# Kernel tuning notes

Measured on AMD Instinct MI355X. Metric: run time of the kernel, lower is better.

## Reference

```python
"""Hybrid decoder trunk: RWKV-7 time-mixing layers followed by MLA layers that share one latent K/V (YOCO-style),
each layer wrapped in a Conformer macaron pair of half-step SwiGLU FFNs, pre-RMSNorm, final RMSNorm.

Inputs:  x (BATCH, SEQ, D_MODEL) float32, positions (BATCH, SEQ) int32, plus all learned parameters.
Output:  (BATCH, SEQ, D_MODEL).
"""
import jax, jax.numpy as jnp
from jax import lax

D_MODEL = 1024
BATCH = 8
SEQ = 4096
DEPTH = 2

N_A_LAYERS = DEPTH // 2
N_B_LAYERS = DEPTH - N_A_LAYERS

RWKV_HEAD_SIZE = 64
RWKV_HEADS = D_MODEL // RWKV_HEAD_SIZE
DECAY_LORA = 64
AAA_LORA = 64
GATE_LORA = 128
GN_EPS = 64e-5

MLA_HEADS = 8
QK_NOPE_DIM = 128
QK_ROPE_DIM = 64
V_HEAD_DIM = 128
Q_LORA_RANK = 512
KV_LORA_RANK = 256
ROPE_THETA = 10000.0
Q_BLOCK = 128
MAX_POS_OFFSET = 2048

D_FF = 2816
RMS_EPS = 1e-6


def rmsnorm(x, g):
    xf = x.astype(jnp.float32)
    y = xf * lax.rsqrt(jnp.mean(xf * xf, axis=-1, keepdims=True) + RMS_EPS)
    return (y * g.astype(jnp.float32)).astype(x.dtype)


def swiglu(x, w_gate, w_up, w_down):
    return (jax.nn.silu(x @ w_gate) * (x @ w_up)) @ w_down


def rope_tables(positions):
    inv_freq = ROPE_THETA ** (-jnp.arange(0, QK_ROPE_DIM, 2, dtype=jnp.float32) / QK_ROPE_DIM)
    ang = positions.astype(jnp.float32)[..., None] * inv_freq
    return jnp.cos(ang), jnp.sin(ang)


def apply_rope(x, cos, sin):
    half = x.shape[-1] // 2
    xf = x.astype(jnp.float32)
    x1, x2 = xf[..., :half], xf[..., half:]
    return jnp.concatenate([x1 * cos - x2 * sin, x2 * cos + x1 * sin], axis=-1).astype(x.dtype)


def wkv7_scan(r, decay, k, v, kk, a):
    B, S, H, N = r.shape

    def step(state, inp):
        r_t, w_t, k_t, v_t, kk_t, a_t = inp
        sa = jnp.einsum("bhvk,bhk->bhv", state, kk_t)
        state = (state * w_t[:, :, None, :]
                 - sa[..., None] * (kk_t * a_t)[:, :, None, :]
                 + v_t[..., None] * k_t[:, :, None, :])
        y_t = jnp.einsum("bhvk,bhk->bhv", state, r_t)
        return state, y_t

    xs = tuple(jnp.moveaxis(t, 1, 0) for t in (r, decay, k, v, kk, a))
    state0 = jnp.zeros((B, H, N, N), jnp.float32)
    _, ys = lax.scan(step, state0, xs)
    return jnp.moveaxis(ys, 0, 1)


def rwkv7_time_mix(x, mix, w_r, w_k, w_v, w_o, w0, w1, w2, a0, a1, a2, g1, g2, k_k, k_a, r_k, gn_w, gn_b):
    B, S, D = x.shape
    H, N = RWKV_HEADS, RWKV_HEAD_SIZE
    f32 = jnp.float32
    xx = jnp.pad(x, ((0, 0), (1, 0), (0, 0)))[:, :-1] - x
    xr, xw, xk, xv, xa, xg = (x + xx * mix[i] for i in range(6))
    r = xr @ w_r
    k = xk @ w_k
    v = xv @ w_v
    w_log = -jax.nn.softplus(-(w0 + jnp.tanh(xw @ w1) @ w2).astype(f32)) - 0.5
    decay = jnp.exp(-jnp.exp(w_log))
    a = jax.nn.sigmoid((a0 + (xa @ a1) @ a2).astype(f32))
    g = jax.nn.sigmoid(xg @ g1) @ g2
    kk = (k * k_k).astype(f32).reshape(B, S, H, N)
    kk = kk * lax.rsqrt(jnp.maximum(jnp.sum(kk * kk, axis=-1, keepdims=True), 1e-24))
    k = k.astype(f32) * (1.0 + (a - 1.0) * k_a.astype(f32))
    heads = lambda t: t.astype(f32).reshape(B, S, H, N)
    rh, kh, vh = heads(r), heads(k), heads(v)
    y = wkv7_scan(rh, heads(decay), kh, vh, kk, heads(a))
    mu = jnp.mean(y, axis=-1, keepdims=True)
    var = jnp.mean(jnp.square(y - mu), axis=-1, keepdims=True)
    yn = ((y - mu) * lax.rsqrt(var + GN_EPS)).reshape(B, S, D) * gn_w.astype(f32) + gn_b.astype(f32)
    bonus = jnp.sum(rh * kh * r_k.astype(f32), axis=-1, keepdims=True) * vh
    out = (yn + bonus.reshape(B, S, D)).astype(x.dtype) * g
    return out @ w_o


def mla_shared_kv(h, kv_norm_g, w_dkv, kv_latent_g, w_ukv, cos, sin):
    B, S, _ = h.shape
    ckv = rmsnorm(h, kv_norm_g) @ w_dkv
    c, k_rope = ckv[..., :KV_LORA_RANK], ckv[..., KV_LORA_RANK:]
    c = rmsnorm(c, kv_latent_g)
    kv = (c @ w_ukv).reshape(B, S, MLA_HEADS, QK_NOPE_DIM + V_HEAD_DIM)
    k_nope, v = kv[..., :QK_NOPE_DIM], kv[..., QK_NOPE_DIM:]
    k_rope = apply_rope(k_rope, cos, sin)
    return k_nope, k_rope, v


def mla_attention(x, w_dq, q_latent_g, w_uq, w_o, k_nope, k_rope, v, cos, sin):
    B, S, _ = x.shape
    q = (rmsnorm(x @ w_dq, q_latent_g) @ w_uq).reshape(B, S, MLA_HEADS, QK_NOPE_DIM + QK_ROPE_DIM)
    q_nope = q[..., :QK_NOPE_DIM]
    q_rope = apply_rope(q[..., QK_NOPE_DIM:], cos[:, :, None, :], sin[:, :, None, :])
    scale = (QK_NOPE_DIM + QK_ROPE_DIM) ** -0.5
    outs = []
    for start in range(0, S, Q_BLOCK):
        end = start + Q_BLOCK
        s = (jnp.einsum("bqhd,bkhd->bhqk", q_nope[:, start:end], k_nope[:, :end])
             + jnp.einsum("bqhd,bkd->bhqk", q_rope[:, start:end], k_rope[:, :end]))
        s = s.astype(jnp.float32) * scale
        mask = (start + jnp.arange(Q_BLOCK))[:, None] >= jnp.arange(end)[None, :]
        p = jax.nn.softmax(jnp.where(mask, s, -1e30), axis=-1).astype(v.dtype)
        outs.append(jnp.einsum("bhqk,bkhd->bqhd", p, v[:, :end]))
    o = jnp.concatenate(outs, axis=1).reshape(B, S, MLA_HEADS * V_HEAD_DIM)
    return o @ w_o


def setup_inputs(seed: int = 0) -> dict:
    key = jax.random.key(seed)
    k = jax.random.split(key, 40)
    f32 = jnp.float32
    D, H, N = D_MODEL, RWKV_HEADS, RWKV_HEAD_SIZE
    na, nb = N_A_LAYERS, N_B_LAYERS
    nrm = lambda i, shape, scale: jax.random.normal(k[i], shape, f32) * scale
    x = nrm(0, (BATCH, SEQ, D), 1.0)
    positions = (jnp.arange(SEQ, dtype=jnp.int32)[None, :]
                 + jax.random.randint(k[1], (BATCH, 1), 0, MAX_POS_OFFSET, dtype=jnp.int32))
    return {
        "x": x,
        "positions": positions,
        "norm_g": 1.0 + nrm(2, (DEPTH, 3, D), 0.02),
        "ffn_w_gate": nrm(3, (DEPTH, 2, D, D_FF), D ** -0.5),
        "ffn_w_up": nrm(4, (DEPTH, 2, D, D_FF), D ** -0.5),
        "ffn_w_down": nrm(5, (DEPTH, 2, D_FF, D), D_FF ** -0.5),
        "rwkv_mix": jax.random.uniform(k[6], (na, 6, D), f32),
        "rwkv_w_r": nrm(7, (na, D, D), D ** -0.5),
        "rwkv_w_k": nrm(8, (na, D, D), D ** -0.5),
        "rwkv_w_v": nrm(9, (na, D, D), D ** -0.5),
        "rwkv_w_o": nrm(10, (na, D, D), D ** -0.5),
        "rwkv_w0": jax.random.uniform(k[11], (na, D), f32, -3.0, 0.5),
        "rwkv_w1": nrm(12, (na, D, DECAY_LORA), D ** -0.5),
        "rwkv_w2": nrm(13, (na, DECAY_LORA, D), 0.1 * DECAY_LORA ** -0.5),
        "rwkv_a0": nrm(14, (na, D), 0.1),
        "rwkv_a1": nrm(15, (na, D, AAA_LORA), D ** -0.5),
        "rwkv_a2": nrm(16, (na, AAA_LORA, D), 0.1 * AAA_LORA ** -0.5),
        "rwkv_g1": nrm(17, (na, D, GATE_LORA), D ** -0.5),
        "rwkv_g2": nrm(18, (na, GATE_LORA, D), GATE_LORA ** -0.5),
        "rwkv_k_k": 0.85 + nrm(19, (na, D), 0.05),
        "rwkv_k_a": 1.0 + nrm(20, (na, D), 0.05),
        "rwkv_r_k": nrm(21, (na, H, N), 0.1),
        "rwkv_gn_w": 1.0 + nrm(22, (na, D), 0.02),
        "rwkv_gn_b": nrm(23, (na, D), 0.02),
        "kv_norm_g": 1.0 + nrm(24, (D,), 0.02),
        "mla_w_dkv": nrm(25, (D, KV_LORA_RANK + QK_ROPE_DIM), D ** -0.5),
        "mla_kv_latent_g": 1.0 + nrm(26, (KV_LORA_RANK,), 0.02),
        "mla_w_ukv": nrm(27, (KV_LORA_RANK, MLA_HEADS * (QK_NOPE_DIM + V_HEAD_DIM)), KV_LORA_RANK ** -0.5),
        "mla_w_dq": nrm(28, (nb, D, Q_LORA_RANK), D ** -0.5),
        "mla_q_latent_g": 1.0 + nrm(29, (nb, Q_LORA_RANK), 0.02),
        "mla_w_uq": nrm(30, (nb, Q_LORA_RANK, MLA_HEADS * (QK_NOPE_DIM + QK_ROPE_DIM)), Q_LORA_RANK ** -0.5),
        "mla_w_o": nrm(31, (nb, MLA_HEADS * V_HEAD_DIM, D), (MLA_HEADS * V_HEAD_DIM) ** -0.5),
        "final_norm_g": 1.0 + nrm(32, (D,), 0.02),
    }


def reference(x, positions, norm_g, ffn_w_gate, ffn_w_up, ffn_w_down,
              rwkv_mix, rwkv_w_r, rwkv_w_k, rwkv_w_v, rwkv_w_o, rwkv_w0, rwkv_w1, rwkv_w2,
              rwkv_a0, rwkv_a1, rwkv_a2, rwkv_g1, rwkv_g2, rwkv_k_k, rwkv_k_a, rwkv_r_k,
              rwkv_gn_w, rwkv_gn_b, kv_norm_g, mla_w_dkv, mla_kv_latent_g, mla_w_ukv,
              mla_w_dq, mla_q_latent_g, mla_w_uq, mla_w_o, final_norm_g):
    cos, sin = rope_tables(positions)
    h = x
    shared_kv = None
    for layer in range(DEPTH):
        if layer == N_A_LAYERS:
            shared_kv = mla_shared_kv(h, kv_norm_g, mla_w_dkv, mla_kv_latent_g, mla_w_ukv, cos, sin)
        h = h + 0.5 * swiglu(rmsnorm(h, norm_g[layer, 0]),
                             ffn_w_gate[layer, 0], ffn_w_up[layer, 0], ffn_w_down[layer, 0])
        hn = rmsnorm(h, norm_g[layer, 1])
        if layer < N_A_LAYERS:
            i = layer
            h = h + rwkv7_time_mix(hn, rwkv_mix[i], rwkv_w_r[i], rwkv_w_k[i], rwkv_w_v[i], rwkv_w_o[i],
                                   rwkv_w0[i], rwkv_w1[i], rwkv_w2[i], rwkv_a0[i], rwkv_a1[i], rwkv_a2[i],
                                   rwkv_g1[i], rwkv_g2[i], rwkv_k_k[i], rwkv_k_a[i], rwkv_r_k[i],
                                   rwkv_gn_w[i], rwkv_gn_b[i])
        else:
            j = layer - N_A_LAYERS
            k_nope, k_rope, v = shared_kv
            h = h + mla_attention(hn, mla_w_dq[j], mla_q_latent_g[j], mla_w_uq[j], mla_w_o[j],
                                  k_nope, k_rope, v, cos, sin)
        h = h + 0.5 * swiglu(rmsnorm(h, norm_g[layer, 2]),
                             ffn_w_gate[layer, 1], ffn_w_up[layer, 1], ffn_w_down[layer, 1])
    return rmsnorm(h, final_norm_g)
```

## Files before the change

### kernel.hip

```cpp
#include <hip/hip_runtime.h>
#include <hip/hip_cooperative_groups.h>
#include <cstdio>
#include <cstdint>
namespace cg = cooperative_groups;

#define LAS __attribute__((address_space(3)))
typedef unsigned short bf16_t;
typedef short bf16x8 __attribute__((ext_vector_type(8)));
typedef float f32x4 __attribute__((ext_vector_type(4)));
typedef float f32x16 __attribute__((ext_vector_type(16)));
typedef unsigned u32x4 __attribute__((ext_vector_type(4)));
typedef unsigned u32x2 __attribute__((ext_vector_type(2)));
typedef float f32x2 __attribute__((ext_vector_type(2)));

constexpr int T = 32768, D = 1024, FF = 2816, SEQ = 4096, NB = 8;
constexpr float RMS_EPS = 1e-6f, GN_EPS = 64e-5f;
constexpr float LOG2E = 1.4426950408889634f;
constexpr float QSCALE = 0.07216878364870322f * 1.4426950408889634f;

constexpr size_t MiB = 1u << 20;
constexpr size_t WS_SLOTH = MiB / 2;
constexpr size_t WS_SLOTC = WS_SLOTH + 2 * MiB;
constexpr size_t WS_SLOTQ = WS_SLOTC + MiB / 2;
constexpr size_t WS_W = 4 * MiB;
// ... 471 lines not shown
            else { if (kb >= 2) tr_item(a.in[18], D, 64 * (kb - 2), nc, nullptr, nullptr, 0, Bt, 256, 32 * nb, 64 * kb, scr, lane); else zero_item(Bt, 256, 32 * nb, 64 * kb, lane); }
            continue; }
        r -= I_LU;
        if (r < 2 * I_KN) { const int q = r / I_KN; r -= q * I_KN; const int kb = r / 32, nb = r % 32;
            const int n0 = 32 * nb, sc = (n0 >> 7) * 256 + (n0 & 127) + q * 128;
            tr_item(a.in[27], 2048, 64 * kb, sc, a.in[26], nullptr, 64 * kb, (bf16_t*)(ws + (q ? W_VT : W_KN)), 256, n0, 64 * kb, scr, lane); continue; }
        r -= 2 * I_KN;
        if (r < I_DQ) { const int kb = r / 16, nb = r % 16;
            tr_item(a.in[28], 512, 64 * kb, 32 * nb, norm_g + (1 * 3 + 1) * D, nullptr, 64 * kb, (bf16_t*)(ws + W_DQ), D, 32 * nb, 64 * kb, scr, lane); continue; }
        r -= I_DQ;
        if (r < I_UQ) { const int kb = r / 48, nb = r % 48; int sc;
            if (nb < 32) { const int n0 = 32 * nb; sc = (n0 >> 7) * 192 + (n0 & 127); }
            else { const int t2 = (nb - 32) >> 3, jj = (nb - 32) & 7, half = jj >> 2, hh = jj & 3; sc = (4 * t2 + hh) * 192 + 128 + 32 * half; }
            tr_item(a.in[30], 1536, 64 * kb, sc, a.in[29], nullptr, 64 * kb, (bf16_t*)(ws + W_UQ), 512, 32 * nb, 64 * kb, scr, lane); continue; }
        r -= I_UQ;
        { const int kb = r / 32, nb = r % 32; tr_item(a.in[31], D, 64 * kb, 32 * nb, nullptr, nullptr, 0, (bf16_t*)(ws + W_MO), D, 32 * nb, 64 * kb, scr, lane); }
    }
    const float* x = a.in[0]; bf16_t* hb = (bf16_t*)(ws + A_HB); float* slotsH = (float*)(ws + WS_SLOTH);
    for (int m = gw; m < T; m += NGW) {
        const f32x4* xr = (const f32x4*)(x + (size_t)m * D) + lane; float ss = 0.f;
#pragma unroll
        for (int j = 0; j < 4; ++j) { const f32x4 v = xr[64 * j]; ss += (v[0] * v[0] + v[1] * v[1]) + (v[2] * v[2] + v[3] * v[3]);
            u32x2 w; w.x = cvt_pk_bf16(v[0], v[1]); w.y = cvt_pk_bf16(v[2], v[3]); *((u32x2*)(hb + (size_t)m * D) + lane + 64 * j) = w; }
        ss = wave_sum(ss);
        if (lane < 16) slotsH[(size_t)m * 16 + lane] = lane == 0 ? ss : 0.f;
    }
    float* cosT = (float*)(ws + A_COS); float* sinT = (float*)(ws + A_SIN);
    for (int i = (F.vcu * 512 + tid); i < T * 32; i += F.G * 512) {
        const int tok = i >> 5, j = i & 31;
        const float inv = exp2f(-(float)j * (13.287712379549449f / 32.0f));
        const float ang = (float)a.pos[tok] * inv;
        const double rev = (double)ang * 0.15915494309189535; const float fr = (float)(rev - floor(rev));
        cosT[i] = __builtin_amdgcn_cosf(fr); sinT[i] = __builtin_amdgcn_sinf(fr);
    }
}

__device__ __forceinline__ void p_premix(const Ctx& F, const Args& a) {
    const float* h = a.out; const float* g = a.in[2] + 1 * D; const float* mix = a.in[6];
    bf16_t* X1 = (bf16_t*)(a.ws + A_X1); bf16_t* XK = (bf16_t*)(a.ws + A_XK); bf16_t* XV = (bf16_t*)(a.ws + A_XV);
    const int tid = fresh_tid(F.wave), lane = tid & 63, wave = __builtin_amdgcn_readfirstlane(tid >> 6);
    const int gw = F.vcu * 8 + wave, NGW = F.G * 8;
    for (int ch = gw; ch < T / 16; ch += NGW) {
        const int t0 = ch * 16;
        f32x4 prev[4], gv[4];
#pragma unroll
        for (int j = 0; j < 4; ++j) gv[j] = *((const f32x4*)g + lane + 64 * j);
        if ((t0 & (SEQ - 1)) == 0) {
#pragma unroll
            for (int j = 0; j < 4; ++j) prev[j] = (f32x4){0.f, 0.f, 0.f, 0.f};
        } else {
            float ss = 0.f;
#pragma unroll
            for (int j = 0; j < 4; ++j) { prev[j] = *((const f32x4*)(h + (size_t)(t0 - 1) * D) + lane + 64 * j); ss += (prev[j][0] * prev[j][0] + prev[j][1] * prev[j][1]) + (prev[j][2] * prev[j][2] + prev[j][3] * prev[j][3]); }
            const float rs = __builtin_amdgcn_rsqf(wave_sum(ss) * (1.0f / 1024.0f) + RMS_EPS);
#pragma unroll
            for (int j = 0; j < 4; ++j) prev[j] = prev[j] * rs * gv[j];
        }
        for (int t = t0; t < t0 + 16; ++t) {
            f32x4 cur[4]; float ss = 0.f;
#pragma unroll
            for (int j = 0; j < 4; ++j) { cur[j] = *((const f32x4*)(h + (size_t)t * D) + lane + 64 * j); ss += (cur[j][0] * cur[j][0] + cur[j][1] * cur[j][1]) + (cur[j][2] * cur[j][2] + cur[j][3] * cur[j][3]); }
            const float rs = __builtin_amdgcn_rsqf(wave_sum(ss) * (1.0f / 1024.0f) + RMS_EPS);
#pragma unroll
            for (int j = 0; j < 4; ++j) {
                const f32x4 hn = cur[j] * rs * gv[j]; const f32x4 xx = prev[j] - hn; prev[j] = hn;
                const f32x4 mr = *((const f32x4*)(mix + 0 * D) + lane + 64 * j), mk = *((const f32x4*)(mix + 2 * D) + lane + 64 * j), mv = *((const f32x4*)(mix + 3 * D) + lane + 64 * j);
                const f32x4 xr = hn + xx * mr, xk = hn + xx * mk, xv = hn + xx * mv;
                u32x2 w;
                w.x = cvt_pk_bf16(xr[0], xr[1]); w.y = cvt_pk_bf16(xr[2], xr[3]); *((u32x2*)(X1 + (size_t)t * 2048) + lane + 64 * j) = w;
                w.x = cvt_pk_bf16(xx[0], xx[1]); w.y = cvt_pk_bf16(xx[2], xx[3]); *((u32x2*)(X1 + (size_t)t * 2048 + 1024) + lane + 64 * j) = w;
                w.x = cvt_pk_bf16(xk[0], xk[1]); w.y = cvt_pk_bf16(xk[2], xk[3]); *((u32x2*)(XK + (size_t)t * D) + lane + 64 * j) = w;
                w.x = cvt_pk_bf16(xv[0], xv[1]); w.y = cvt_pk_bf16(xv[2], xv[3]); *((u32x2*)(XV + (size_t)t * D) + lane + 64 * j) = w;
            }
        }
    }
}

constexpr int TC = 32;
__device__ __forceinline__ void p_scan(const Ctx& F, const Args& a) {
    const bf16_t* Rb = (const bf16_t*)(a.ws + A_R); const bf16_t* Kb = (const bf16_t*)(a.ws + A_KK); const bf16_t* Vb = (const bf16_t*)(a.ws + A_VV);
    const bf16_t* Eb = (const bf16_t*)(a.ws + A_E); const bf16_t* Ab = (const bf16_t*)(a.ws + A_AA); bf16_t* Gb = (bf16_t*)(a.ws + A_G);
    const float* k_k = a.in[19]; const float* k_a = a.in[20]; const float* r_k = a.in[21]; const float* gn_w = a.in[22]; const float* gn_b = a.in[23];
    LAS float* sR = (LAS float*)(F.lds); LAS float* sW = sR + TC * 64; LAS float* sK = sW + TC * 64; LAS float* sV = sK + TC * 64;
    LAS float* sKK = sV + TC * 64; LAS float* sKA = sKK + TC * 64; LAS float* sY = sKA + TC * 64; LAS float* sBo = sY + TC * 64;
    const int tid = fresh_tid(F.wave), lane = tid & 63, wave = __builtin_amdgcn_readfirstlane(tid >> 6);
    const int irow = wave * 8 + (lane >> 3), kseg = (lane & 7) * 8;
    const int ptt = tid >> 4, pc = (tid & 15) * 4;
    for (int unit0 = F.vcu; unit0 < 2 * NB * 16; unit0 += F.G) {
        const int unit = unit0 & 127; const bool shadow = unit0 >= 128;
        const int b = unit >> 4, hd = unit & 15; const int cbase = hd * 64;
        float S[8];
#pragma unroll
        for (int j = 0; j < 8; ++j) S[j] = 0.f;
        const f32x4 kkv = *(const f32x4*)(k_k + cbase + pc), kav = *(const f32x4*)(k_a + cbase + pc), rkv = *(const f32x4*)(r_k + cbase + pc);
        const f32x4 gw = *(const f32x4*)(gn_w + cbase + pc), gb = *(const f32x4*)(gn_b + cbase + pc);
        for (int c0 = 0; c0 < SEQ; c0 += TC) {
            const size_t gidx = (size_t)(b * SEQ + c0 + ptt) * D + cbase + pc;
            {
                const f32x4 r = unpack4(*(const u32x2*)(Rb + gidx)), k = unpack4(*(const u32x2*)(Kb + gidx)), v = unpack4(*(const u32x2*)(Vb + gidx));
                const f32x4 e = unpack4(*(const u32x2*)(Eb + gidx)), aa = unpack4(*(const u32x2*)(Ab + gidx));
                f32x4 kk = k * kkv; float ss = (kk[0] * kk[0] + kk[1] * kk[1]) + (kk[2] * kk[2] + kk[3] * kk[3]); ss = red16(ss);
                kk = kk * __builtin_amdgcn_rsqf(fmaxf(ss, 1e-24f));
                const f32x4 kp = k * (1.0f + (aa - 1.0f) * kav);
                const f32x4 rk = r * kp * rkv; const float bo = red16((rk[0] + rk[1]) + (rk[2] + rk[3]));
                f32x4 w;
#pragma unroll
                for (int i = 0; i < 4; ++i) w[i] = __builtin_amdgcn_exp2f(-e[i] * LOG2E);
                const int o = ptt * 64 + pc;
                *(LAS f32x4*)(sR + o) = r; *(LAS f32x4*)(sW + o) = w; *(LAS f32x4*)(sK + o) = kp; *(LAS f32x4*)(sV + o) = v; *(LAS f32x4*)(sKK + o) = kk; *(LAS f32x4*)(sKA + o) = kk * aa;
                if ((tid & 15) == 0) sBo[ptt] = bo;
            }
            __syncthreads();
#pragma unroll 2
            for (int t = 0; t < TC; ++t) {
                const int o = t * 64 + kseg;
                const f32x4 kk0 = *(const LAS f32x4*)(sKK + o), kk1 = *(const LAS f32x4*)(sKK + o + 4);
                const f32x4 w0 = *(const LAS f32x4*)(sW + o), w1 = *(const LAS f32x4*)(sW + o + 4);
                const f32x4 ka0 = *(const LAS f32x4*)(sKA + o), ka1 = *(const LAS f32x4*)(sKA + o + 4);
                const f32x4 kp0 = *(const LAS f32x4*)(sK + o), kp1 = *(const LAS f32x4*)(sK + o + 4);
                const f32x4 r0 = *(const LAS f32x4*)(sR + o), r1 = *(const LAS f32x4*)(sR + o + 4);
                const float vv = sV[t * 64 + irow];
                float sa = ((S[0] * kk0[0] + S[1] * kk0[1]) + (S[2] * kk0[2] + S[3] * kk0[3])) + ((S[4] * kk1[0] + S[5] * kk1[1]) + (S[6] * kk1[2] + S[7] * kk1[3]));
                sa = red8(sa);
#pragma unroll
                for (int j = 0; j < 4; ++j) { S[j] = S[j] * w0[j] + (vv * kp0[j] - sa * ka0[j]); S[4 + j] = S[4 + j] * w1[j] + (vv * kp1[j] - sa * ka1[j]); }
                float y = ((S[0] * r0[0] + S[1] * r0[1]) + (S[2] * r0[2] + S[3] * r0[3])) + ((S[4] * r1[0] + S[5] * r1[1]) + (S[6] * r1[2] + S[7] * r1[3]));
                y = red8(y);
                if ((lane & 7) == 0) sY[t * 64 + irow] = y;
            }
            __syncthreads();
            {
                const int o = ptt * 64 + pc;
                const f32x4 y = *(const LAS f32x4*)(sY + o), v = *(const LAS f32x4*)(sV + o);
                const float mu = red16((y[0] + y[1]) + (y[2] + y[3])) * (1.0f / 64.0f);
                const f32x4 d = y - mu; const float var = red16((d[0] * d[0] + d[1] * d[1]) + (d[2] * d[2] + d[3] * d[3])) * (1.0f / 64.0f);
                const float rs = __builtin_amdgcn_rsqf(var + GN_EPS); const float bo = sBo[ptt];
                const f32x4 gg = unpack4(*(const u32x2*)(Gb + gidx));
                const f32x4 ov = (d * rs * gw + gb + v * bo) * gg;
                u32x2 w; w.x = cvt_pk_bf16(ov[0], ov[1]); w.y = cvt_pk_bf16(ov[2], ov[3]); if (!shadow) *(u32x2*)(Gb + gidx) = w;
            }
            __syncthreads();
        }
    }
}


__device__ __forceinline__ void p_scan2(const Ctx& F, const Args& a) {
    const bf16_t* Rb = (const bf16_t*)(a.ws + A_R); const bf16_t* Kb = (const bf16_t*)(a.ws + A_KK); const bf16_t* Vb = (const bf16_t*)(a.ws + A_VV);
    const bf16_t* Eb = (const bf16_t*)(a.ws + A_E); const bf16_t* Ab = (const bf16_t*)(a.ws + A_AA); bf16_t* Yb = (bf16_t*)(a.ws + A_G); float* Bon = (float*)(a.ws + A_BON);
    const float* k_k = a.in[19]; const float* k_a = a.in[20]; const float* r_k = a.in[21];
    LAS float* sR = (LAS float*)(F.lds); LAS float* sW = sR + TC * 64; LAS float* sK = sW + TC * 64; LAS float* sV = sK + TC * 64;
    LAS float* sKK = sV + TC * 64; LAS float* sKA = sKK + TC * 64; LAS float* sY = sKA + TC * 64;
    const int tid = fresh_tid(F.wave), lane = tid & 63, wave = __builtin_amdgcn_readfirstlane(tid >> 6);
    const int lrow = wave * 4 + (lane >> 4), kseg = (lane & 15) * 4;
    const int ptt = tid >> 4, pc = (tid & 15) * 4;
    for (int unit = F.vcu; unit < 2 * NB * 16; unit += F.G) {
        const int bh = unit >> 1, half = unit & 1, b = bh >> 4, hd = bh & 15, cbase = hd * 64;
        f32x4 S = (f32x4){0.f, 0.f, 0.f, 0.f};
        const f32x4 kkv = *(const f32x4*)(k_k + cbase + pc), kav = *(const f32x4*)(k_a + cbase + pc), rkv = *(const f32x4*)(r_k + cbase + pc);
        size_t gidx = (size_t)(b * SEQ + ptt) * D + cbase + pc;
        u32x2 qr = *(const u32x2*)(Rb + gidx), qk = *(const u32x2*)(Kb + gidx), qv = *(const u32x2*)(Vb + gidx), qe = *(const u32x2*)(Eb + gidx), qa = *(const u32x2*)(Ab + gidx);
        for (int c0 = 0; c0 < SEQ; c0 += TC) {
            {
                const f32x4 r = unpack4(qr), k = unpack4(qk), v = unpack4(qv), e = unpack4(qe), aa = unpack4(qa);
                f32x4 kk = k * kkv; float ss = (kk[0] * kk[0] + kk[1] * kk[1]) + (kk[2] * kk[2] + kk[3] * kk[3]); ss = red16(ss);
                kk = kk * __builtin_amdgcn_rsqf(fmaxf(ss, 1e-24f));
                const f32x4 kp = k * (1.0f + (aa - 1.0f) * kav);
                const f32x4 rk = r * kp * rkv; const float bo = red16((rk[0] + rk[1]) + (rk[2] + rk[3]));
                f32x4 w;
#pragma unroll
                for (int i = 0; i < 4; ++i) w[i] = __builtin_amdgcn_exp2f(-e[i] * LOG2E);
                const int o = ptt * 64 + pc;
                *(LAS f32x4*)(sR + o) = r; *(LAS f32x4*)(sW + o) = w; *(LAS f32x4*)(sK + o) = kp; *(LAS f32x4*)(sV + o) = v; *(LAS f32x4*)(sKK + o) = kk; *(LAS f32x4*)(sKA + o) = kk * aa;
                if (half == 0 && (tid & 15) == 0) Bon[(size_t)(b * SEQ + c0 + ptt) * 16 + hd] = bo;
            }
            __syncthreads();
            if (c0 + TC < SEQ) { gidx += (size_t)TC * D;
                qr = *(const u32x2*)(Rb + gidx); qk = *(const u32x2*)(Kb + gidx); qv = *(const u32x2*)(Vb + gidx); qe = *(const u32x2*)(Eb + gidx); qa = *(const u32x2*)(Ab + gidx); }
#pragma unroll 4
            for (int t = 0; t < TC; ++t) {
                const int o = t * 64 + kseg;
                const f32x4 kk = *(const LAS f32x4*)(sKK + o), w = *(const LAS f32x4*)(sW + o), ka = *(const LAS f32x4*)(sKA + o), kp = *(const LAS f32x4*)(sK + o), r = *(const LAS f32x4*)(sR + o);
                const float vv = sV[t * 64 + half * 32 + lrow];
                f32x2 p2 = (f32x2){S[0], S[1]} * (f32x2){kk[0], kk[1]}; p2 = (f32x2){S[2], S[3]} * (f32x2){kk[2], kk[3]} + p2;
                float sa = red16(p2[0] + p2[1]);
                S = S * w + (kp * vv - ka * sa);
                f32x2 y2 = (f32x2){S[0], S[1]} * (f32x2){r[0], r[1]}; y2 = (f32x2){S[2], S[3]} * (f32x2){r[2], r[3]} + y2;
                sY[t * 512 + tid] = y2[0] + y2[1];
            }
            __syncthreads();
            {
                const int tok = tid >> 4, r2 = (tid & 15) * 2;
                const LAS f32x4* q = (const LAS f32x4*)(sY + tok * 512 + r2 * 16);
                f32x4 s0 = (q[0] + q[1]) + (q[2] + q[3]), s1 = (q[4] + q[5]) + (q[6] + q[7]);
                *(unsigned*)(Yb + (size_t)(b * SEQ + c0 + tok) * D + cbase + half * 32 + r2) = cvt_pk_bf16((s0[0] + s0[1]) + (s0[2] + s0[3]), (s1[0] + s1[1]) + (s1[2] + s1[3]));
            }
        }
        __syncthreads();
    }
}
__device__ __forceinline__ void p_post(const Ctx& F, const Args& a) {
    bf16_t* Yb = (bf16_t*)(a.ws + A_G); const bf16_t* Vb = (const bf16_t*)(a.ws + A_VV); const bf16_t* Gg = (const bf16_t*)(a.ws + A_E); const float* Bon = (const float*)(a.ws + A_BON);
    const float* gn_w = a.in[22]; const float* gn_b = a.in[23];
    const int tid = fresh_tid(F.wave), grp = tid >> 4, gl = tid & 15;
    for (int item = F.vcu * 32 + grp; item < T * 16; item += F.G * 32) {
        const int tok = item >> 4, hd = item & 15; const size_t idx = (size_t)tok * D + hd * 64 + 4 * gl;
        const f32x4 y = unpack4(*(const u32x2*)(Yb + idx)), v = unpack4(*(const u32x2*)(Vb + idx)), g = unpack4(*(const u32x2*)(Gg + idx));
        const float bo = Bon[(size_t)tok * 16 + hd];
        const f32x4 gw = *(const f32x4*)(gn_w + hd * 64 + 4 * gl), gb = *(const f32x4*)(gn_b + hd * 64 + 4 * gl);
        const float mu = red16((y[0] + y[1]) + (y[2] + y[3])) * (1.0f / 64.0f);
        const f32x4 d = y - mu; const float var = red16((d[0] * d[0] + d[1] * d[1]) + (d[2] * d[2] + d[3] * d[3])) * (1.0f / 64.0f);
        const float rs = __builtin_amdgcn_rsqf(var + GN_EPS);
        const f32x4 ov = (d * rs * gw + gb + v * bo) * g;
        u32x2 w; w.x = cvt_pk_bf16(ov[0], ov[1]); w.y = cvt_pk_bf16(ov[2], ov[3]); *(u32x2*)(Yb + idx) = w;
    }
}

constexpr int KROW = 400, VROW = 144, KBUF = 64 * KROW, VBUF = 128 * VROW, ABUF = KBUF + VBUF;
__device__ __forceinline__ void attn_unit(LAS unsigned char* lds, const bf16_t* qn, const bf16_t* qr, const bf16_t* kn, const bf16_t* kr, const bf16_t* vt, bf16_t* o_out, int b, int h, int qb, int wave_s) {
    const int tid = fresh_tid(wave_s), lane = tid & 63, wid = __builtin_amdgcn_readfirstlane(tid >> 6), r32 = lane & 31, hi = lane >> 5;
    const int tok0 = b * SEQ, q0 = qb * 256 + wid * 32;
    bf16x8 qf[12];
    { const size_t tq = (size_t)(tok0 + q0 + r32);
#pragma unroll
      for (int d = 0; d < 8; ++d) qf[d] = *(const bf16x8*)(qn + tq * D + h * 128 + d * 16 + hi * 8);
#pragma unroll
      for (int d = 0; d < 4; ++d) qf[8 + d] = *(const bf16x8*)(qr + tq * 512 + h * 64 + d * 16 + hi * 8); }
    const int NT = (qb + 1) * 4;
    const int kkey0 = tid >> 4, kch0 = tid & 15;
    const int rkey = tid >> 3, rch = tid & 7;
    const int vrow0 = tid >> 3, vch = tid & 7;
    const bf16_t* gk0 = kn + (size_t)(tok0 + kkey0) * D + h * 128 + kch0 * 8;
    const bf16_t* gk1 = gk0 + (size_t)32 * D;
    const bf16_t* gr = kr + (size_t)(tok0 + rkey) * 64 + rch * 8;
    const bf16_t* gv0 = vt + (size_t)(h * 128 + vrow0) * T + tok0 + vch * 8;
    const bf16_t* gv1 = gv0 + (size_t)64 * T;
    const int lk0 = kkey0 * KROW + kch0 * 16, lk1 = lk0 + 32 * KROW, lr = rkey * KROW + 256 + rch * 16, lv0 = KBUF + vrow0 * VROW + vch * 16, lv1 = lv0 + 64 * VROW;
    const int pr = (r32 & 0x13) | ((r32 & 4) << 1) | ((r32 & 8) >> 1);
    const int kfo = pr * KROW + hi * 16, vfo = KBUF + r32 * VROW + hi * 16;
    u32x4 ld0, ld1, ld2, ld3, ld4;
    ld0 = *(const u32x4*)gk0; ld1 = *(const u32x4*)gk1; ld2 = *(const u32x4*)gr; ld3 = *(const u32x4*)gv0; ld4 = *(const u32x4*)gv1;
    __syncthreads();
    *(LAS u32x4*)(lds + lk0) = ld0; *(LAS u32x4*)(lds + lk1) = ld1; *(LAS u32x4*)(lds + lr) = ld2; *(LAS u32x4*)(lds + lv0) = ld3; *(LAS u32x4*)(lds + lv1) = ld4;
    __syncthreads();
    float mrun = -1e30f, lrun = 0.f;
    f32x16 o[4];
#pragma unroll
    for (int d = 0; d < 4; ++d) o[d] = f32x16{};
    for (int t = 0; t < NT; ++t) {
        const int cb = (t & 1) * ABUF, nb = ((t + 1) & 1) * ABUF;
        const bool more = (t + 1 < NT);
        if (more) { const size_t ko = (size_t)(t + 1) * 64 * D, ro = (size_t)(t + 1) * 64 * 64, vo = (size_t)(t + 1) * 64;
            ld0 = *(const u32x4*)(gk0 + ko); ld1 = *(const u32x4*)(gk1 + ko); ld2 = *(const u32x4*)(gr + ro); ld3 = *(const u32x4*)(gv0 + vo); ld4 = *(const u32x4*)(gv1 + vo); }
        if (64 * t <= q0 + 31) {
            f32x16 s0 = f32x16{}, s1 = f32x16{};
#pragma unroll
            for (int d = 0; d < 12; ++d) {
                const bf16x8 k0 = *(const LAS bf16x8*)(lds + cb + kfo + d * 32), k1 = *(const LAS bf16x8*)(lds + cb + kfo + 32 * KROW + d * 32);
                s0 = __builtin_amdgcn_mfma_f32_32x32x16_bf16(k0, qf[d], s0, 0, 0, 0);
                s1 = __builtin_amdgcn_mfma_f32_32x32x16_bf16(k1, qf[d], s1, 0, 0, 0);
            }
            if (64 * t + 63 > q0) {
                const int qi = q0 + r32, kb0 = 64 * t + 8 * hi;
#pragma unroll
                for (int r = 0; r < 16; ++r) { const int key = kb0 + 16 * (r >> 3) + (r & 7); if (key > qi) s0[r] = -1e30f; if (key + 32 > qi) s1[r] = -1e30f; }
            }
            float mx = fmaxf(s0[0], s1[0]);
#pragma unroll
            for (int r = 1; r < 16; ++r) mx = fmaxf(mx, fmaxf(s0[r], s1[r]));
            mx = fmaxf(mx, __shfl_xor(mx, 32));
            const float mnew = fmaxf(mrun, mx); const float alpha = __builtin_amdgcn_exp2f(mrun - mnew); mrun = mnew;
            float ps = 0.f;
#pragma unroll
            for (int r = 0; r < 16; ++r) { s0[r] = __builtin_amdgcn_exp2f(s0[r] - mnew); s1[r] = __builtin_amdgcn_exp2f(s1[r] - mnew); ps += s0[r] + s1[r]; }
            lrun = lrun * alpha + ps;
#pragma unroll
            for (int d = 0; d < 4; ++d) o[d] = o[d] * alpha;
            bf16x8 pf[4];
            { u32x4 w;
              w.x = cvt_pk_bf16(s0[0], s0[1]); w.y = cvt_pk_bf16(s0[2], s0[3]); w.z = cvt_pk_bf16(s0[4], s0[5]); w.w = cvt_pk_bf16(s0[6], s0[7]); pf[0] = __builtin_bit_cast(bf16x8, w);
              w.x = cvt_pk_bf16(s0[8], s0[9]); w.y = cvt_pk_bf16(s0[10], s0[11]); w.z = cvt_pk_bf16(s0[12], s0[13]); w.w = cvt_pk_bf16(s0[14], s0[15]); pf[1] = __builtin_bit_cast(bf16x8, w);
              w.x = cvt_pk_bf16(s1[0], s1[1]); w.y = cvt_pk_bf16(s1[2], s1[3]); w.z = cvt_pk_bf16(s1[4], s1[5]); w.w = cvt_pk_bf16(s1[6], s1[7]); pf[2] = __builtin_bit_cast(bf16x8, w);
              w.x = cvt_pk_bf16(s1[8], s1[9]); w.y = cvt_pk_bf16(s1[10], s1[11]); w.z = cvt_pk_bf16(s1[12], s1[13]); w.w = cvt_pk_bf16(s1[14], s1[15]); pf[3] = __builtin_bit_cast(bf16x8, w); }
#pragma unroll
            for (int d = 0; d < 4; ++d)
#pragma unroll
                for (int ks = 0; ks < 4; ++ks) {
                    const bf16x8 vf = *(const LAS bf16x8*)(lds + cb + vfo + d * 32 * VROW + ks * 32);
                    o[d] = __builtin_amdgcn_mfma_f32_32x32x16_bf16(vf, pf[ks], o[d], 0, 0, 0);
                }
        }
        if (more) { *(LAS u32x4*)(lds + nb + lk0) = ld0; *(LAS u32x4*)(lds + nb + lk1) = ld1; *(LAS u32x4*)(lds + nb + lr) = ld2; *(LAS u32x4*)(lds + nb + lv0) = ld3; *(LAS u32x4*)(lds + nb + lv1) = ld4; }
        __syncthreads();
    }
    lrun += __shfl_xor(lrun, 32);
    const float rl = __builtin_amdgcn_rcpf(lrun);
    bf16_t* op = o_out + (size_t)(tok0 + q0 + r32) * D + h * 128 + 4 * hi;
#pragma unroll
    for (int d = 0; d < 4; ++d)
#pragma unroll
        for (int r4 = 0; r4 < 4; ++r4) { u32x2 w; w.x = cvt_pk_bf16(o[d][4 * r4] * rl, o[d][4 * r4 + 1] * rl); w.y = cvt_pk_bf16(o[d][4 * r4 + 2] * rl, o[d][4 * r4 + 3] * rl);
            *(u32x2*)(op + 32 * d + 8 * r4) = w; }
}
__device__ __forceinline__ void p_attn(const Ctx& F, const Args& a) {
    const bf16_t* qn = (const bf16_t*)(a.ws + A_QN); const bf16_t* qr = (const bf16_t*)(a.ws + A_QR);
    const bf16_t* kn = (const bf16_t*)(a.ws + A_KN); const bf16_t* kr = (const bf16_t*)(a.ws + A_KR); const bf16_t* vt = (const bf16_t*)(a.ws + A_VT);
    bf16_t* oo = (bf16_t*)(a.ws + A_QN);
    for (int p = F.vcu; p < 512; p += F.G) {
        const int bh = p >> 3, s = p & 7;
        attn_unit(F.lds, qn, qr, kn, kr, vt, oo, bh >> 3, bh & 7, 15 - s, F.wave);
        attn_unit(F.lds, qn, qr, kn, kr, vt, oo, bh >> 3, bh & 7, s, F.wave);
    }
}

__device__ __forceinline__ void p_final(const Ctx& F, const Args& a) {
    float* h = a.out; const float* g = a.in[32];
    const int tid = fresh_tid(F.wave), lane = tid & 63, wave = __builtin_amdgcn_readfirstlane(tid >> 6);
    const int gw = F.vcu * 8 + wave, NGW = F.G * 8;
    f32x4 gv[4];
#pragma unroll
    for (int j = 0; j < 4; ++j) gv[j] = *((const f32x4*)g + lane + 64 * j);
    for (int m = gw; m < T; m += NGW) {
        f32x4 v[4]; float ss = 0.f;
#pragma unroll
        for (int j = 0; j < 4; ++j) { v[j] = *((const f32x4*)(h + (size_t)m * D) + lane + 64 * j); ss += (v[j][0] * v[j][0] + v[j][1] * v[j][1]) + (v[j][2] * v[j][2] + v[j][3] * v[j][3]); }
        const float rs = __builtin_amdgcn_rsqf(wave_sum(ss) * (1.0f / 1024.0f) + RMS_EPS);
#pragma unroll
        for (int j = 0; j < 4; ++j) *((f32x4*)(h + (size_t)m * D) + lane + 64 * j) = v[j] * rs * gv[j];
    }
}

__device__ __forceinline__ void my_grid_sync(unsigned* cnt, unsigned G, int wave_s) {
    asm volatile("s_waitcnt vmcnt(0) lgkmcnt(0)" ::: "memory");
    __syncthreads();
    if (fresh_tid(wave_s) == 0) {
        __builtin_amdgcn_fence(__ATOMIC_RELEASE, "agent");
        asm volatile("s_waitcnt vmcnt(0)" ::: "memory");
        __hip_atomic_fetch_add(cnt, 1u, __ATOMIC_RELAXED, __HIP_MEMORY_SCOPE_AGENT);
        while (__hip_atomic_load(cnt, __ATOMIC_RELAXED, __HIP_MEMORY_SCOPE_AGENT) < G) __builtin_amdgcn_s_sleep(4);
        __builtin_amdgcn_fence(__ATOMIC_ACQUIRE, "agent");
        asm volatile("s_waitcnt vmcnt(0)" ::: "memory");
    }
    __syncthreads();
}
#define GSYNC() do { my_grid_sync(bar_words + 64 * bar_idx, (unsigned)F.G, F.wave); ++bar_idx; } while (0)
#define RUN_GEMM(EPI_T, epi, Aptr, lda_, Bptr, ldb_, M_, N_, K_) do { pg8::Gemm g_{(const bf16_t*)(Aptr), (lda_), (const bf16_t*)(Bptr), (ldb_), (M_), (N_), (K_)}; \
    pg8::StaticOrder S_; S_.init((M_), (N_), F.G, (int)blockIdx.x); pg8::gemm_phase<EPI_T>(F.lds, g_, S_, (epi), F.wave); } while (0)
// ... 134 lines not shown
```

Measured before the change: 4.825 ms.

## Halve scan lanes per state row and software-pipeline LDS loads in WKV scan

Each lane in the RWKV-7 scan now holds 8 state columns instead of 4, so a row's reduction spans 8 lanes rather than 16. Only the first four waves run the recurrence, and the per-step LDS reads are double-buffered so the next token's operands load while the current step computes. The intent is to shorten the shuffle reduction on the serial critical path and hide LDS latency. In exchange, per-lane register use goes up and half the waves sit idle during the scan phase, which leaves less parallelism available to hide latency.

After: 4.749 ms. About the same (-1.6%).

```diff
diff --git a/kernel.hip b/kernel.hip
--- a/kernel.hip
+++ b/kernel.hip
@@ -647,11 +647,11 @@
     LAS float* sR = (LAS float*)(F.lds); LAS float* sW = sR + TC * 64; LAS float* sK = sW + TC * 64; LAS float* sV = sK + TC * 64;
     LAS float* sKK = sV + TC * 64; LAS float* sKA = sKK + TC * 64; LAS float* sY = sKA + TC * 64;
     const int tid = fresh_tid(F.wave), lane = tid & 63, wave = __builtin_amdgcn_readfirstlane(tid >> 6);
-    const int lrow = wave * 4 + (lane >> 4), kseg = (lane & 15) * 4;
+    const int lrow = wave * 8 + (lane >> 3), kseg = (lane & 7) * 8;
     const int ptt = tid >> 4, pc = (tid & 15) * 4;
     for (int unit = F.vcu; unit < 2 * NB * 16; unit += F.G) {
         const int bh = unit >> 1, half = unit & 1, b = bh >> 4, hd = bh & 15, cbase = hd * 64;
-        f32x4 S = (f32x4){0.f, 0.f, 0.f, 0.f};
+        f32x4 S0 = (f32x4){0.f, 0.f, 0.f, 0.f}, S1 = (f32x4){0.f, 0.f, 0.f, 0.f};
         const f32x4 kkv = *(const f32x4*)(k_k + cbase + pc), kav = *(const f32x4*)(k_a + cbase + pc), rkv = *(const f32x4*)(r_k + cbase + pc);
         size_t gidx = (size_t)(b * SEQ + ptt) * D + cbase + pc;
         u32x2 qr = *(const u32x2*)(Rb + gidx), qk = *(const u32x2*)(Kb + gidx), qv = *(const u32x2*)(Vb + gidx), qe = *(const u32x2*)(Eb + gidx), qa = *(const u32x2*)(Ab + gidx);
@@ -672,22 +672,32 @@
             __syncthreads();
             if (c0 + TC < SEQ) { gidx += (size_t)TC * D;
                 qr = *(const u32x2*)(Rb + gidx); qk = *(const u32x2*)(Kb + gidx); qv = *(const u32x2*)(Vb + gidx); qe = *(const u32x2*)(Eb + gidx); qa = *(const u32x2*)(Ab + gidx); }
-#pragma unroll 4
-            for (int t = 0; t < TC; ++t) {
-                const int o = t * 64 + kseg;
-                const f32x4 kk = *(const LAS f32x4*)(sKK + o), w = *(const LAS f32x4*)(sW + o), ka = *(const LAS f32x4*)(sKA + o), kp = *(const LAS f32x4*)(sK + o), r = *(const LAS f32x4*)(sR + o);
-                const float vv = sV[t * 64 + half * 32 + lrow];
-                f32x2 p2 = (f32x2){S[0], S[1]} * (f32x2){kk[0], kk[1]}; p2 = (f32x2){S[2], S[3]} * (f32x2){kk[2], kk[3]} + p2;
-                float sa = red16(p2[0] + p2[1]);
-                S = S * w + (kp * vv - ka * sa);
-                f32x2 y2 = (f32x2){S[0], S[1]} * (f32x2){r[0], r[1]}; y2 = (f32x2){S[2], S[3]} * (f32x2){r[2], r[3]} + y2;
-                sY[t * 512 + tid] = y2[0] + y2[1];
+            if (wave < 4) {
+#define SCAN_LD(P, tt) { const int o_ = (tt) * 64 + kseg; \
+                kk0##P = *(const LAS f32x4*)(sKK + o_); kk1##P = *(const LAS f32x4*)(sKK + o_ + 4); w0##P = *(const LAS f32x4*)(sW + o_); w1##P = *(const LAS f32x4*)(sW + o_ + 4); \
+                ka0##P = *(const LAS f32x4*)(sKA + o_); ka1##P = *(const LAS f32x4*)(sKA + o_ + 4); kp0##P = *(const LAS f32x4*)(sK + o_); kp1##P = *(const LAS f32x4*)(sK + o_ + 4); \
+                r0##P = *(const LAS f32x4*)(sR + o_); r1##P = *(const LAS f32x4*)(sR + o_ + 4); vv##P = sV[(tt) * 64 + half * 32 + lrow]; }
+#define SCAN_STEP(P, tt) { f32x4 p4 = S0 * kk0##P; p4 = S1 * kk1##P + p4; const float sa = red8((p4[0] + p4[1]) + (p4[2] + p4[3])); \
+                S0 = S0 * w0##P + (kp0##P * vv##P - ka0##P * sa); S1 = S1 * w1##P + (kp1##P * vv##P - ka1##P * sa); \
+                f32x4 y4 = S0 * r0##P; y4 = S1 * r1##P + y4; sY[(tt) * 256 + tid] = (y4[0] + y4[1]) + (y4[2] + y4[3]); }
+                f32x4 kk0A, kk1A, w0A, w1A, ka0A, ka1A, kp0A, kp1A, r0A, r1A; float vvA;
+                f32x4 kk0B, kk1B, w0B, w1B, ka0B, ka1B, kp0B, kp1B, r0B, r1B; float vvB;
+                SCAN_LD(A, 0)
+#pragma unroll 2
+                for (int t = 0; t < TC; t += 2) {
+                    SCAN_LD(B, t + 1)
+                    SCAN_STEP(A, t)
+                    SCAN_LD(A, (t + 2 < TC) ? t + 2 : t)
+                    SCAN_STEP(B, t + 1)
+                }
+#undef SCAN_LD
+#undef SCAN_STEP
             }
             __syncthreads();
             {
                 const int tok = tid >> 4, r2 = (tid & 15) * 2;
-                const LAS f32x4* q = (const LAS f32x4*)(sY + tok * 512 + r2 * 16);
-                f32x4 s0 = (q[0] + q[1]) + (q[2] + q[3]), s1 = (q[4] + q[5]) + (q[6] + q[7]);
+                const LAS f32x4* q = (const LAS f32x4*)(sY + tok * 256 + r2 * 8);
+                const f32x4 s0 = q[0] + q[1], s1 = q[2] + q[3];
                 *(unsigned*)(Yb + (size_t)(b * SEQ + c0 + tok) * D + cbase + half * 32 + r2) = cvt_pk_bf16((s0[0] + s0[1]) + (s0[2] + s0[3]), (s1[0] + s1[1]) + (s1[2] + s1[3]));
             }
         }
```
